# Kernel tuning notes

Measured on AMD Instinct MI355X. Metric: run time of the kernel, lower is better.

The kernel has to match this reference:

```python
import math
import jax
import jax.numpy as jnp
from jax import lax
import numpy as np

D_MODEL = 2048
BATCH = 2
SEQ = 16384
DEPTH = 2

HEAD_DIM = 64
NSA_HEADS = 16
NSA_KV_HEADS = 2
NSA_HPG = NSA_HEADS // NSA_KV_HEADS
CMP_LEN = 32
CMP_STRIDE = 16
CMP_HIDDEN = 128
SLC_BLOCK = 64
N_SELECT = 16
NSA_WINDOW = 512
FORCE_BONUS = 1e4
SWA_HEADS = 16
SWA_KV_HEADS = 2
SWA_HPG = SWA_HEADS // SWA_KV_HEADS
SWA_WINDOW = 128
REL_BUCKETS = 32
REL_EXACT = 16
REL_MAX_DIST = 2048
PEER_HEADS = 8
PEER_NKEYS = 128
PEER_EXPERTS = PEER_NKEYS * PEER_NKEYS
PEER_QDIM = 256
PEER_TOPK = 16
PEER_CHUNK = 128

Q_BLOCK = 128
NEG = -1e30
RMS_EPS = 1e-6
NSA_Q_W = NSA_HEADS * HEAD_DIM
NSA_KV_W = NSA_KV_HEADS * HEAD_DIM
NSA_GATE_W = NSA_HEADS * 3
SWA_Q_W = SWA_HEADS * HEAD_DIM
SWA_KV_W = SWA_KV_HEADS * HEAD_DIM
MIX_WIDTH = NSA_Q_W + SWA_Q_W
PROJ_SPLITS = (NSA_Q_W, NSA_KV_W, NSA_KV_W, NSA_KV_W, NSA_KV_W, NSA_KV_W, NSA_KV_W, NSA_GATE_W, SWA_Q_W, SWA_KV_W, SWA_KV_W)
PROJ_WIDTH = sum(PROJ_SPLITS)
SLC_OFFSETS = (-1, 0, 1, 2, 3)
SLC_WEIGHTS = (1.0, 2.0, 2.0, 2.0, 1.0)


def rmsnorm(x, g):
    xf = x.astype(jnp.float32)
    y = xf * lax.rsqrt(jnp.mean(xf * xf, axis=-1, keepdims=True) + RMS_EPS)
    return (y * g.astype(jnp.float32)).astype(x.dtype)


def rel_bucket(dist):
    d = jnp.maximum(dist, 0)
    n_log = REL_BUCKETS - REL_EXACT
    large = REL_EXACT + (jnp.log(jnp.maximum(d, 1).astype(jnp.float32) / REL_EXACT)
                         / math.log(REL_MAX_DIST / REL_EXACT) * n_log).astype(jnp.int32)
    large = jnp.minimum(large, REL_BUCKETS - 1)
    return jnp.where(d < REL_EXACT, d, large)


def masked_softmax(logits, valid):
    p = jax.nn.softmax(jnp.where(valid, logits, NEG), axis=-1)
    return jnp.where(valid, p, 0.0)


def compress(k, pos, w1, w2):
    B, S, G, Dh = k.shape
    chunks = k.reshape(B, S // CMP_STRIDE, CMP_STRIDE, G, Dh)
    blocks = jnp.concatenate([chunks[:, :-1], chunks[:, 1:]], axis=2)
    blocks = blocks + pos[None, None, :, None, :]
    flat = jnp.moveaxis(blocks, 3, 2).reshape(B, blocks.shape[1], G, CMP_LEN * Dh)
    return jax.nn.gelu(flat @ w1) @ w2


def hybrid_mixer(xn, w_in, cmp_pos_k, cmp_w1_k, cmp_w2_k, cmp_pos_v, cmp_w1_v, cmp_w2_v,
                 sinks, rel_bias, w_out):
    B, S, _ = xn.shape
    f32 = jnp.float32
    GA, GB = NSA_KV_HEADS, SWA_KV_HEADS
    NS = S // SLC_BLOCK
    n_sel = min(N_SELECT, NS)
    scale = HEAD_DIM ** -0.5
    offs = [int(c) for c in np.cumsum(PROJ_SPLITS)[:-1]]
    (q_a, kc, vc, ks, vs, kw, vw, gate_a, q_b, k_b, v_b) = jnp.split(xn @ w_in, offs, axis=-1)

    q_a = q_a.reshape(B, S, GA, NSA_HPG, HEAD_DIM)
    q_b = q_b.reshape(B, S, GB, SWA_HPG, HEAD_DIM)
    gate_a = jax.nn.sigmoid(gate_a).reshape(B, S, GA, NSA_HPG, 3)
    kc_c = compress(kc.reshape(B, S, GA, HEAD_DIM), cmp_pos_k, cmp_w1_k, cmp_w2_k)
    vc_c = compress(vc.reshape(B, S, GA, HEAD_DIM), cmp_pos_v, cmp_w1_v, cmp_w2_v)
    n_cmp = kc_c.shape[1]
    cmp_end = jnp.arange(n_cmp) * CMP_STRIDE + CMP_LEN - 1
    ks_blk = ks.reshape(B, NS, SLC_BLOCK, GA, HEAD_DIM).transpose(0, 3, 1, 2, 4)
    vs_blk = vs.reshape(B, NS, SLC_BLOCK, GA, HEAD_DIM).transpose(0, 3, 1, 2, 4)
    pad_a = ((0, 0), (NSA_WINDOW, 0), (0, 0), (0, 0))
    kw_pad = jnp.pad(kw.reshape(B, S, GA, HEAD_DIM), pad_a)
    vw_pad = jnp.pad(vw.reshape(B, S, GA, HEAD_DIM), pad_a)
    pad_b = ((0, 0), (SWA_WINDOW, 0), (0, 0), (0, 0))
    kb_pad = jnp.pad(k_b.reshape(B, S, GB, HEAD_DIM), pad_b)
    vb_pad = jnp.pad(v_b.reshape(B, S, GB, HEAD_DIM), pad_b)

    bias_a = rel_bias[:, :NSA_HEADS].reshape(REL_BUCKETS, GA, NSA_HPG).astype(f32)
    bias_b = rel_bias[:, NSA_HEADS:].reshape(REL_BUCKETS, GB, SWA_HPG).astype(f32)
    sink = sinks.astype(f32).reshape(1, GB, SWA_HPG, 1, 1)
    b_idx = jnp.arange(B)[:, None, None, None]
    g_idx = jnp.arange(GA)[None, :, None, None]
    blk_ids = jnp.arange(NS)
    slc_tok = jnp.arange(SLC_BLOCK)

    def token_bias(table, dist):
        return table[rel_bucket(dist)].transpose(2, 3, 0, 1)

    def query_block(i):
        q0 = i * Q_BLOCK
        pos_q = q0 + jnp.arange(Q_BLOCK)
        qa = lax.dynamic_slice_in_dim(q_a, q0, Q_BLOCK, axis=1)
        dt = qa.dtype

        dist_c = pos_q[:, None] - cmp_end[None, :]
        lg_c = jnp.einsum('bqghd,bcgd->bghqc', qa, kc_c, preferred_element_type=f32) * scale
        p_cmp = masked_softmax(lg_c + token_bias(bias_a, dist_c), dist_c >= 0)
        o_cmp = jnp.einsum('bghqc,bcgd->bqghd', p_cmp.astype(dt), vc_c)

        imp = jnp.pad(p_cmp.sum(axis=2), ((0, 0), (0, 0), (0, 0), (1, 1)))
        imp_s = jnp.zeros(imp.shape[:-1] + (NS,), f32)
        for r, w in zip(SLC_OFFSETS, SLC_WEIGHTS):
            imp_s = imp_s + w * imp[..., r + 1: r + 2 + 4 * (NS - 1): 4]
        cb = pos_q[:, None] // SLC_BLOCK
        j = blk_ids[None, :]
        forced = (j == 0) | (j == cb) | (j == cb - 1)
        score = jnp.where(j > cb, NEG, imp_s + jnp.where(forced, FORCE_BONUS, 0.0))
        _, sel = lax.top_k(score, n_sel)
        ks_g = ks_blk[b_idx, g_idx, sel].reshape(B, GA, Q_BLOCK, n_sel * SLC_BLOCK, HEAD_DIM)
        vs_g = vs_blk[b_idx, g_idx, sel].reshape(B, GA, Q_BLOCK, n_sel * SLC_BLOCK, HEAD_DIM)
        kpos = (sel[..., None] * SLC_BLOCK + slc_tok).reshape(B, GA, Q_BLOCK, n_sel * SLC_BLOCK)
        dist_s = pos_q[:, None] - kpos
        bias_s = jnp.moveaxis(bias_a[rel_bucket(dist_s), g_idx], -1, 2)
        lg_s = jnp.einsum('bqghd,bgqkd->bghqk', qa, ks_g, preferred_element_type=f32) * scale
        p_s = masked_softmax(lg_s + bias_s, (dist_s >= 0)[:, :, None])
        o_slc = jnp.einsum('bghqk,bgqkd->bqghd', p_s.astype(dt), vs_g)

        La = Q_BLOCK + NSA_WINDOW
        kwin = lax.dynamic_slice_in_dim(kw_pad, q0, La, axis=1)
        vwin = lax.dynamic_slice_in_dim(vw_pad, q0, La, axis=1)
        kpos_w = q0 - NSA_WINDOW + jnp.arange(La)
        dist_w = pos_q[:, None] - kpos_w[None, :]
        valid_w = (dist_w >= 0) & (dist_w < NSA_WINDOW) & (kpos_w[None, :] >= 0)
        lg_w = jnp.einsum('bqghd,blgd->bghql', qa, kwin, preferred_element_type=f32) * scale
        p_w = masked_softmax(lg_w + token_bias(bias_a, dist_w), valid_w)
        o_win = jnp.einsum('bghql,blgd->bqghd', p_w.astype(dt), vwin)

        g = lax.dynamic_slice_in_dim(gate_a, q0, Q_BLOCK, axis=1)
        o_a = g[..., 0:1] * o_cmp + g[..., 1:2] * o_slc + g[..., 2:3] * o_win

        qb = lax.dynamic_slice_in_dim(q_b, q0, Q_BLOCK, axis=1)
        Lb = Q_BLOCK + SWA_WINDOW
        kbw = lax.dynamic_slice_in_dim(kb_pad, q0, Lb, axis=1)
        vbw = lax.dynamic_slice_in_dim(vb_pad, q0, Lb, axis=1)
        kpos_b = q0 - SWA_WINDOW + jnp.arange(Lb)
        dist_b = pos_q[:, None] - kpos_b[None, :]
        valid_b = (dist_b >= 0) & (dist_b < SWA_WINDOW) & (kpos_b[None, :] >= 0)
        lg_b = jnp.einsum('bqghd,blgd->bghql', qb, kbw, preferred_element_type=f32) * scale
        lg_b = jnp.where(valid_b, lg_b + token_bias(bias_b, dist_b), NEG)
        m = jnp.maximum(lg_b.max(axis=-1, keepdims=True), sink)
        e = jnp.exp(lg_b - m)
        p_b = e / (e.sum(axis=-1, keepdims=True) + jnp.exp(sink - m))
        o_b = jnp.einsum('bghql,blgd->bqghd', p_b.astype(dt), vbw)

        return jnp.concatenate([o_a.reshape(B, Q_BLOCK, NSA_Q_W),
                                o_b.reshape(B, Q_BLOCK, SWA_Q_W)], axis=-1)

    out = lax.map(query_block, jnp.arange(S // Q_BLOCK))
    out = out.transpose(1, 0, 2, 3).reshape(B, S, MIX_WIDTH)
    return out @ w_out


def peer(xn, wq, subkeys, u, v):
    B, S, D = xn.shape
    T = B * S
    xt = xn.reshape(T, D)
    q = (xt @ wq).reshape(T, PEER_HEADS, 2, PEER_QDIM // 2).astype(jnp.float32)
    s1 = jnp.einsum('thd,nd->thn', q[:, :, 0], subkeys[0].astype(jnp.float32))
    s2 = jnp.einsum('thd,nd->thn', q[:, :, 1], subkeys[1].astype(jnp.float32))
    v1, i1 = lax.top_k(s1, PEER_TOPK)
    v2, i2 = lax.top_k(s2, PEER_TOPK)
    cand = (v1[..., :, None] + v2[..., None, :]).reshape(T, PEER_HEADS, PEER_TOPK * PEER_TOPK)
    sc, ci = lax.top_k(cand, PEER_TOPK)
    e1 = jnp.take_along_axis(i1, ci // PEER_TOPK, axis=-1)
    e2 = jnp.take_along_axis(i2, ci % PEER_TOPK, axis=-1)
    idx = e1 * PEER_NKEYS + e2
    gate = jax.nn.softmax(sc, axis=-1).astype(xn.dtype)
    n_ch = T // PEER_CHUNK

    def chunk(args):
        xc, ic, gc = args
        h = jax.nn.gelu(jnp.einsum('cd,chkd->chk', xc, u[ic]))
        return jnp.einsum('chk,chkd->cd', gc * h, v[ic])

    out = lax.map(chunk, (xt.reshape(n_ch, PEER_CHUNK, D),
                          idx.reshape(n_ch, PEER_CHUNK, PEER_HEADS, PEER_TOPK),
                          gate.reshape(n_ch, PEER_CHUNK, PEER_HEADS, PEER_TOPK)))
    return out.reshape(B, S, D)


def setup_inputs(seed: int = 0) -> dict:
    key = jax.random.key(seed)
    ks = jax.random.split(key, 18)

    def nrm(k, shape, s):
        return jax.random.normal(k, shape, jnp.float32) * s

    return {
        'x': nrm(ks[0], (BATCH, SEQ, D_MODEL), 1.0),
        'attn_norm': 1.0 + nrm(ks[1], (DEPTH, D_MODEL), 0.02),
        'w_in': nrm(ks[2], (DEPTH, D_MODEL, PROJ_WIDTH), D_MODEL ** -0.5),
        'cmp_pos_k': nrm(ks[3], (DEPTH, CMP_LEN, HEAD_DIM), 0.1),
        'cmp_w1_k': nrm(ks[4], (DEPTH, CMP_LEN * HEAD_DIM, CMP_HIDDEN), (CMP_LEN * HEAD_DIM) ** -0.5),
        'cmp_w2_k': nrm(ks[5], (DEPTH, CMP_HIDDEN, HEAD_DIM), CMP_HIDDEN ** -0.5),
        'cmp_pos_v': nrm(ks[6], (DEPTH, CMP_LEN, HEAD_DIM), 0.1),
        'cmp_w1_v': nrm(ks[7], (DEPTH, CMP_LEN * HEAD_DIM, CMP_HIDDEN), (CMP_LEN * HEAD_DIM) ** -0.5),
        'cmp_w2_v': nrm(ks[8], (DEPTH, CMP_HIDDEN, HEAD_DIM), CMP_HIDDEN ** -0.5),
        'sinks': nrm(ks[9], (DEPTH, SWA_HEADS), 0.5),
        'w_out': nrm(ks[10], (DEPTH, MIX_WIDTH, D_MODEL), MIX_WIDTH ** -0.5),
        'ffn_norm': 1.0 + nrm(ks[11], (DEPTH, D_MODEL), 0.02),
        'peer_wq': nrm(ks[12], (DEPTH, D_MODEL, PEER_HEADS * PEER_QDIM), D_MODEL ** -0.5),
# ... rest of the reference not shown
```

## Files before the change

### kernel.hip

```cpp
#include <hip/hip_runtime.h>
#include <cstdio>
#include <cstdint>
__device__ __forceinline__ int opaque_tid() { int t = threadIdx.x; asm volatile("" : "+v"(t)); return t; }
namespace pg8 {
#define PG8_LAS __attribute__((address_space(3)))
typedef unsigned short bf16_t;
typedef short bf16x8 __attribute__((ext_vector_type(8)));
typedef float f32x4 __attribute__((ext_vector_type(4)));
typedef unsigned u32x4 __attribute__((ext_vector_type(4)));
constexpr int BM = 256, BK = 64, HALF = 128, HTB = HALF * BK * 2  , STAGE_BYTES = 8 * HTB, NXCD = 8, WGM = 8;

__host__ __device__ __forceinline__ int lds_byte(int r, int c) { const int st = (r >> 4) * 2 + (c >> 5), rr = r & 15, cc = c & 31, ob = rr * 64 + cc * 2; return st * 1024 + (ob ^ (((ob >> 9) & 1) << 5)); }
__host__ __device__ __forceinline__ void stage_rc(int b, int& R, int& C) { const int st = b / 1024, sb = b % 1024, swz = sb ^ (((sb >> 9) & 1) << 5); R = (st >> 1) * 16 + swz / 64; C = (st & 1) * 32 + (swz % 64) / 2; }
__host__ __device__ __forceinline__ int perm32(int rho) { const int n = rho >> 4, i = rho & 15; return 8 * (i >> 2) + 4 * n + (i & 3); }

struct Unit { int pm, pn; };
struct Gemm { const bf16_t* A; const bf16_t* Bt; int M, N, K; };

struct StaticOrder {
    int nM, nN, nwg, G, c;
    __host__ __device__ void init(int M, int N, int G_, int c_) { nM = M / BM; nN = N / BM; nwg = nM * nN; G = G_; c = c_; }
    __host__ __device__ bool next(int i, Unit& u) const {
        const long L = (long)i * G + c; if (L >= nwg) return false;
        int wgid = (int)L; { const int q = nwg / NXCD, r = nwg % NXCD, xcd = wgid % NXCD, off = wgid / NXCD; wgid = (xcd < r ? xcd * (q + 1) : r * (q + 1) + (xcd - r) * q) + off; }
// ... 802 lines not shown
            if (sub == 0) nsel[tq] = n;
        }
        LDS_WAIT();
        {
            const int hh = lane & 15, qd = lane >> 4, hd = hh & 7;
            const LAS float* bias_s = bias + (g * 8 + hd) * 32;
            const float b31s = bias_s[31];

#pragma unroll 1
            for (int qi = 0; qi < 4; ++qi) {
                const int qp = q0 + qi;
                const bf16_t* pr = Pb + (size_t)qp * NP;
                bf16x8 qf[2];
#pragma unroll
                for (int kk = 0; kk < 2; ++kk) qf[kk] = *(const bf16x8*)(pr + C_QA + (g * 8 + hd) * 64 + kk * 32 + qd * 8);
                float qs2 = sumsq8(qf[0]) + sumsq8(qf[1]); qs2 += __shfl_xor(qs2, 16); qs2 += __shfl_xor(qs2, 32);
                const float m = sqrtf(qs2) * knS + bmaxA; float l = 0.f;
                const bool lowc = hh < 8;
                const bf16x8 zero8 = {0, 0, 0, 0, 0, 0, 0, 0};
                bf16x8 qlo[2], qhi[2];
#pragma unroll
                for (int kk = 0; kk < 2; ++kk) { qlo[kk] = lowc ? qf[kk] : zero8; qhi[kk] = lowc ? zero8 : qf[kk]; }
                const int hs = hh >> 3;
                f32x4 o[4];
#pragma unroll
                for (int dt = 0; dt < 4; ++dt) o[dt] = (f32x4){0.f, 0.f, 0.f, 0.f};
                const int ns = __builtin_amdgcn_readfirstlane(nsel[qi]);
                int jb = __builtin_amdgcn_readfirstlane(sel[qi * 16]);
                bf16x8 ka[4][2];
#pragma unroll
                for (int t = 0; t < 4; ++t)
#pragma unroll
                    for (int kk = 0; kk < 2; ++kk) ka[t][kk] = *(const bf16x8*)(ksf + (size_t)jb * 4096 + ((t * 2 + kk) * 64 + lane) * 8);
#pragma unroll 1
                for (int k = 0; k < ns; ++k) {
                    bf16x8 va[2][4], kn[4][2];
#pragma unroll
                    for (int j = 0; j < 2; ++j)
#pragma unroll
                        for (int dt = 0; dt < 4; ++dt) va[j][dt] = *(const bf16x8*)(vst + (size_t)jb * 4096 + ((j * 4 + dt) * 64 + lane) * 8);
                    const int jn = __builtin_amdgcn_readfirstlane(sel[qi * 16 + (k + 1 < ns ? k + 1 : k)]);
#pragma unroll
                    for (int t = 0; t < 4; ++t)
#pragma unroll
                        for (int kk = 0; kk < 2; ++kk) kn[t][kk] = *(const bf16x8*)(ksf + (size_t)jn * 4096 + ((t * 2 + kk) * 64 + lane) * 8);
                    f32x4 s[2];
#pragma unroll
                    for (int u = 0; u < 2; ++u) {
                        s[u] = (f32x4){0.f, 0.f, 0.f, 0.f};
#pragma unroll
                        for (int kk = 0; kk < 2; ++kk) { s[u] = MFMA16(ka[2 * u][kk], qlo[kk], s[u]); s[u] = MFMA16(ka[2 * u + 1][kk], qhi[kk], s[u]); }
                    }
                    if (qp - (jb * 64 + 63) >= 1513) {
                        const float cst = b31s - m;
#pragma unroll
                        for (int u = 0; u < 2; ++u)
#pragma unroll
                            for (int r = 0; r < 4; ++r) s[u][r] = s[u][r] * SC2 + cst;
                    } else {
#pragma unroll
                        for (int u = 0; u < 2; ++u)
#pragma unroll
                            for (int r = 0; r < 4; ++r) {
                                const int dist = qp - (jb * 64 + 16 * (2 * u + hs) + 4 * qd + r);
                                const float bb = bias_s[rel_bucket(dist < 0 ? 0 : dist)];
                                s[u][r] = dist >= 0 ? s[u][r] * SC2 + (bb - m) : NEGF;
                            }
                    }
                    float sum = 0.f;
#pragma unroll
                    for (int u = 0; u < 2; ++u)
#pragma unroll
                        for (int r = 0; r < 4; ++r) { const float p = ex2(s[u][r]); s[u][r] = p; sum += p; }
                    l += sum;
                    {
                        const bf16x8 p8 = pack8(s[0][0], s[0][1], s[0][2], s[0][3], s[1][0], s[1][1], s[1][2], s[1][3]);
                        const bf16x8 plo = lowc ? p8 : zero8, phi = lowc ? zero8 : p8;
#pragma unroll
                        for (int dt = 0; dt < 4; ++dt) { o[dt] = MFMA16(va[0][dt], plo, o[dt]); o[dt] = MFMA16(va[1][dt], phi, o[dt]); }
                    }
                    jb = jn;
#pragma unroll
                    for (int t = 0; t < 4; ++t)
#pragma unroll
                        for (int kk = 0; kk < 2; ++kk) ka[t][kk] = kn[t][kk];
                }
                float lt = l + __shfl_xor(l, 16); lt += __shfl_xor(lt, 32); lt += __shfl_xor(lt, 8);
#pragma unroll
                for (int dt = 0; dt < 4; ++dt)
#pragma unroll
                    for (int r = 0; r < 4; ++r) o[dt][r] += __shfl_xor(o[dt][r], 8);
                const float gt1 = sigmoidf_(bf2f(Pb[(size_t)qp * NP + C_GATE + (g * 8 + hd) * 3 + 1]));
                const float inv = lt > 0.f ? gt1 / lt : 0.f;
                if (hh < 8) {
#pragma unroll
                    for (int dt = 0; dt < 4; ++dt)
#pragma unroll
                        for (int r = 0; r < 4; ++r) olds[(qi * 8 + hh) * 65 + 16 * dt + 4 * qd + r] += o[dt][r] * inv;
                }
            }
        }
        LDS_WAIT();
        {
            int lw = lane; asm volatile("" : "+v"(lw));
            const int c = lw & 31, hi = lw >> 5, h = c & 7, qpos = q0 + (c >> 3);
            const size_t mrow = (size_t)(b * S + qpos);
            const bf16_t* prow = P + mrow * NP;
            const float gt2 = sigmoidf_(bf2f(prow[C_GATE + (g * 8 + h) * 3 + 2]));
            bf16x8 qfw[4];
#pragma unroll
            for (int kk = 0; kk < 4; ++kk) qfw[kk] = *(const bf16x8*)(prow + C_QA + (g * 8 + h) * 64 + kk * 16 + hi * 8);
            float qnW; { float qn2 = sumsq8(qfw[0]) + sumsq8(qfw[1]) + sumsq8(qfw[2]) + sumsq8(qfw[3]); qn2 += __shfl_xor(qn2, 32); qnW = sqrtf(qn2); }
            float m = qnW * knW + bmaxA, l = 0.f;
            f32x16 o0, o1;
#pragma unroll
            for (int r = 0; r < 16; ++r) { o0[r] = 0.f; o1[r] = 0.f; }
            window_branch<512>(kwf, vwt, lw, qfw, lutW + h * LUTW_STRIDE + 32, q0, qpos, c, hi, m, l, o0, o1);
            const float lt = l + __shfl_xor(l, 32), inv = lt > 0.f ? gt2 / lt : 0.f;
            bf16_t* orow = O + mrow * D + (g * 8 + h) * 64;
#pragma unroll
            for (int dt = 0; dt < 2; ++dt)
#pragma unroll
                for (int q4 = 0; q4 < 4; ++q4) {
                    const f32x16& oo = dt ? o1 : o0;
                    const int d0 = dt * 32 + 8 * q4 + 4 * hi;
                    const float e0 = oo[4 * q4] * inv + olds[c * 65 + d0], e1 = oo[4 * q4 + 1] * inv + olds[c * 65 + d0 + 1];
                    const float e2 = oo[4 * q4 + 2] * inv + olds[c * 65 + d0 + 2], e3 = oo[4 * q4 + 3] * inv + olds[c * 65 + d0 + 3];
                    u32x2 w; w.x = pk2(e0, e1); w.y = pk2(e2, e3);
                    *(u32x2*)(orow + d0) = w;
                }
        }
        LDS_WAIT();
    }
}

DI unsigned ordf(float f) { const unsigned u = __builtin_bit_cast(unsigned, f); return (u & 0x80000000u) ? ~u : (u | 0x80000000u); }
DI float unordf(unsigned k) { const unsigned u = (k & 0x80000000u) ? (k & 0x7fffffffu) : ~k; return __builtin_bit_cast(float, u); }

DI void peer_half_topk(const bf16_t* qrow  , const bf16_t* subk  , int hi, int lane, LAS unsigned* ltop) {
    unsigned keys[64];
    asm volatile("" : "+v"(subk));
#pragma unroll
    for (int rt = 0; rt < 4; ++rt) {
        f32x16 acc;
#pragma unroll
        for (int r = 0; r < 16; ++r) acc[r] = 0.f;
#pragma unroll
        for (int kk = 0; kk < 8; ++kk) {
            const bf16x8 af = *(const bf16x8*)(subk + (size_t)(rt * 32) * 128 + kk * 16);
            const bf16x8 bf = *(const bf16x8*)(qrow + kk * 16);
            acc = MFMA32(af, bf, acc);
        }
#pragma unroll
        for (int r = 0; r < 16; ++r) { const int n = rt * 32 + crow(r, hi); keys[rt * 16 + r] = (ordf(acc[r]) & ~0x7Fu) | (unsigned)(127 - n); }
    }
#pragma unroll 1
    for (int k = 0; k < 16; ++k) {
        unsigned mx = keys[0];
#pragma unroll
        for (int i = 1; i < 64; ++i) mx = mx > keys[i] ? mx : keys[i];
        const unsigned om = (unsigned)__shfl_xor((int)mx, 32);
        mx = mx > om ? mx : om;
        ltop[k * 64 + lane] = mx;
#pragma unroll
        for (int i = 0; i < 64; ++i) keys[i] = keys[i] == mx ? 0u : keys[i];
    }
}

DI void phase_peer_select(const Args& a, int layer, LAS unsigned char* lds) {
    const int tid = opaque_tid(), lane = tid & 63, wave = tid >> 6;
    const int gw = blockIdx.x * 8 + wave, NGW = gridDim.x * 8;
    unsigned char* ws = a.ws;
    const bf16_t* Q2 = (const bf16_t*)(ws + WS_Q2);
    const bf16_t* subk = (const bf16_t*)(ws + WS_SUBK) + (size_t)layer * 2 * 128 * 128;
    int* IDX = (int*)(ws + WS_IDX);
    float* GATE = (float*)(ws + WS_GATE);
    LAS unsigned* lt1 = (LAS unsigned*)(lds + wave * 8192);
    LAS unsigned* lt2 = lt1 + 1024;
    const int c = lane & 31, hi = lane >> 5, tl = c >> 3, h = c & 7;
#pragma unroll 1
    for (int unit = gw; unit < M / 4; unit += NGW) {
        const size_t m = (size_t)unit * 4 + tl;
        const bf16_t* qrow = Q2 + m * D + h * 256 + hi * 8;
        peer_half_topk(qrow, subk + (size_t)c * 128 + hi * 8, hi, lane, lt1);
        peer_half_topk(qrow + 128, subk + 128 * 128 + (size_t)c * 128 + hi * 8, hi, lane, lt2);
        LDS_WAIT();
        unsigned t1[16], t2[16];
#pragma unroll
        for (int i = 0; i < 16; ++i) { t1[i] = lt1[i * 64 + lane]; t2[i] = lt2[i * 64 + lane]; }
        unsigned ck[16][16];
#pragma unroll
        for (int x = 0; x < 16; ++x)
#pragma unroll
            for (int y = 0; y < 16; ++y)
                if ((x + 1) * (y + 1) <= 16) ck[x][y] = (ordf(unordf(t1[x] & ~0x7Fu) + unordf(t2[y] & ~0x7Fu)) & ~0xFFu) | (unsigned)(255 - (x * 16 + y));
        const float scmax = unordf(ck[0][0] & ~0xFFu);
        int* ip = IDX + m * 128 + h * 16; float* gp = GATE + m * 128 + h * 16;
        float sum = 0.f;
#pragma unroll 1
        for (int k = 0; k < 16; ++k) {
            unsigned mx = 0u;
#pragma unroll
            for (int x = 0; x < 16; ++x)
#pragma unroll
                for (int y = 0; y < 16; ++y)
                    if ((x + 1) * (y + 1) <= 16) mx = mx > ck[x][y] ? mx : ck[x][y];
#pragma unroll
            for (int x = 0; x < 16; ++x)
#pragma unroll
                for (int y = 0; y < 16; ++y)
                    if ((x + 1) * (y + 1) <= 16) ck[x][y] = ck[x][y] == mx ? 0u : ck[x][y];
            const int ci = 255 - (int)(mx & 0xFFu);
            const int e = (int)(127u - (lt1[(ci >> 4) * 64 + lane] & 0x7Fu)) * 128 + (int)(127u - (lt2[(ci & 15) * 64 + lane] & 0x7Fu));
            const float ek = __expf(unordf(mx & ~0xFFu) - scmax);
            sum += ek;
            if (hi == 0) { ip[k] = e; gp[k] = ek; }
        }
        if (hi == 0) ((float*)(ws + WS_GSUM))[m * 8 + h] = 1.f / sum;
        LDS_WAIT();
    }
}

#define FP8_LO(w) __builtin_amdgcn_cvt_pk_f32_fp8((int)(w), false)
#define FP8_HI(w) __builtin_amdgcn_cvt_pk_f32_fp8((int)(w), true)
DI float dot16(const float (&x)[32], int o, const u32x4 w) {
    const f32x2 a0 = FP8_LO(w.x), a1 = FP8_HI(w.x), a2 = FP8_LO(w.y), a3 = FP8_HI(w.y), a4 = FP8_LO(w.z), a5 = FP8_HI(w.z), a6 = FP8_LO(w.w), a7 = FP8_HI(w.w);
    return (x[o + 0] * a0.x + x[o + 1] * a0.y + x[o + 2] * a1.x + x[o + 3] * a1.y) + (x[o + 4] * a2.x + x[o + 5] * a2.y + x[o + 6] * a3.x + x[o + 7] * a3.y)
         + (x[o + 8] * a4.x + x[o + 9] * a4.y + x[o + 10] * a5.x + x[o + 11] * a5.y) + (x[o + 12] * a6.x + x[o + 13] * a6.y + x[o + 14] * a7.x + x[o + 15] * a7.y);
}
DI float dot16p(const u32x4 xa, const u32x4 xb, const u32x4 w) {
    const f32x2 a0 = FP8_LO(w.x), a1 = FP8_HI(w.x), a2 = FP8_LO(w.y), a3 = FP8_HI(w.y), a4 = FP8_LO(w.z), a5 = FP8_HI(w.z), a6 = FP8_LO(w.w), a7 = FP8_HI(w.w);
    return (bflo(xa.x) * a0.x + bfhi(xa.x) * a0.y + bflo(xa.y) * a1.x + bfhi(xa.y) * a1.y) + (bflo(xa.z) * a2.x + bfhi(xa.z) * a2.y + bflo(xa.w) * a3.x + bfhi(xa.w) * a3.y)
         + (bflo(xb.x) * a4.x + bfhi(xb.x) * a4.y + bflo(xb.y) * a5.x + bfhi(xb.y) * a5.y) + (bflo(xb.z) * a6.x + bfhi(xb.z) * a6.y + bflo(xb.w) * a7.x + bfhi(xb.w) * a7.y);
}
DI void axpy16(float (&acc)[32], int o, float g, const u32x4 w) {
    const f32x2 a0 = FP8_LO(w.x), a1 = FP8_HI(w.x), a2 = FP8_LO(w.y), a3 = FP8_HI(w.y), a4 = FP8_LO(w.z), a5 = FP8_HI(w.z), a6 = FP8_LO(w.w), a7 = FP8_HI(w.w);
    acc[o + 0] += g * a0.x; acc[o + 1] += g * a0.y; acc[o + 2] += g * a1.x; acc[o + 3] += g * a1.y; acc[o + 4] += g * a2.x; acc[o + 5] += g * a2.y; acc[o + 6] += g * a3.x; acc[o + 7] += g * a3.y;
    acc[o + 8] += g * a4.x; acc[o + 9] += g * a4.y; acc[o + 10] += g * a5.x; acc[o + 11] += g * a5.y; acc[o + 12] += g * a6.x; acc[o + 13] += g * a6.y; acc[o + 14] += g * a7.x; acc[o + 15] += g * a7.y;
}
DI void gat_load8(const unsigned char* base, int idlo, int idhi, int g4, unsigned lo16, u32x4 (&buf)[8]) {
    const int ids = g4 < 16 ? idlo : idhi, e0 = (g4 & 15) * 4;
#pragma unroll
    for (int j = 0; j < 4; ++j) { const unsigned of = (unsigned)__shfl(ids, e0 + j) * (unsigned)D + lo16; buf[2 * j] = *(const u32x4*)(base + of); buf[2 * j + 1] = *(const u32x4*)(base + of + 1024u); }
}
DI float dots4(const u32x4 (&xp)[4], const u32x4 b0, const u32x4 b1, const u32x4 b2, const u32x4 b3, const u32x4 b4, const u32x4 b5, const u32x4 b6, const u32x4 b7, int lane) {
    const float d0 = dot16p(xp[0], xp[1], b0) + dot16p(xp[2], xp[3], b1); __builtin_amdgcn_sched_barrier(0);
    const float d1 = dot16p(xp[0], xp[1], b2) + dot16p(xp[2], xp[3], b3); __builtin_amdgcn_sched_barrier(0);
    const float d2 = dot16p(xp[0], xp[1], b4) + dot16p(xp[2], xp[3], b5); __builtin_amdgcn_sched_barrier(0);
    const float d3 = dot16p(xp[0], xp[1], b6) + dot16p(xp[2], xp[3], b7); __builtin_amdgcn_sched_barrier(0);
    const bool p1 = lane & 1, p2 = lane & 2;
    const float b0s = (p1 ? d1 : d0) + __shfl_xor(p1 ? d0 : d1, 1);
    const float b1s = (p1 ? d3 : d2) + __shfl_xor(p1 ? d2 : d3, 1);
    float cs = (p2 ? b1s : b0s) + __shfl_xor(p2 ? b0s : b1s, 2);
    cs += __shfl_xor(cs, 4); cs += __shfl_xor(cs, 8); cs += __shfl_xor(cs, 16); cs += __shfl_xor(cs, 32);
    return cs;
}
DI void phase_peer_u(const Args& a, int layer) {
    const int tid = opaque_tid(), lane = tid & 63, wave = tid >> 6;
    const int gw = blockIdx.x * 8 + wave, NGW = gridDim.x * 8;
    unsigned char* ws = a.ws;
    const bf16_t* XN = (const bf16_t*)(ws + WS_XN);
    const unsigned char* U = ws + WS_U + (size_t)layer * NEXP * D;
    const unsigned lo16 = (unsigned)lane * 16u;
    const int* IDX = (const int*)(ws + WS_IDX);
    float* GATE = (float*)(ws + WS_GATE);
    const float* GSUM = (const float*)(ws + WS_GSUM);
    int m = gw;
    if (m < M) {
        int idA = IDX[(size_t)m * 128 + lane], idB = IDX[(size_t)m * 128 + 64 + lane];
        u32x4 xp[4];
#pragma unroll
        for (int q = 0; q < 4; ++q) xp[q] = *(const u32x4*)(XN + (size_t)m * D + (q >> 1) * 1024 + lane * 16 + (q & 1) * 8);
        u32x4 cur[8];
        gat_load8(U, idA, idB, 0, lo16, cur);
#pragma unroll 1
        for (; m < M; m += NGW) {
            const int mn = m + NGW < M ? m + NGW : m;
            const int idAn = IDX[(size_t)mn * 128 + lane], idBn = IDX[(size_t)mn * 128 + 64 + lane];
            u32x4 xpn[4];
#pragma unroll
            for (int q = 0; q < 4; ++q) xpn[q] = *(const u32x4*)(XN + (size_t)mn * D + (q >> 1) * 1024 + lane * 16 + (q & 1) * 8);
            const float glA = GATE[(size_t)m * 128 + lane] * GSUM[(size_t)m * 8 + (lane >> 4)] * (1.f / V_SCALE);
            const float glB = GATE[(size_t)m * 128 + 64 + lane] * GSUM[(size_t)m * 8 + 4 + (lane >> 4)] * (1.f / V_SCALE);
            float ghA = 0.f, ghB = 0.f;
            const float rstdu = __builtin_bit_cast(float, __builtin_amdgcn_readfirstlane(__builtin_bit_cast(int, rsqrtf(wave_sum(lane < 32 ? ((const float*)(ws + WS_RSS))[((size_t)layer * M + m) * 32 + lane] : 0.f) * (1.f / D) + 1e-6f) * (1.f / U_SCALE))));
#pragma unroll 1
            for (int g4 = 0; g4 < 32; ++g4) {
                u32x4 nxt[8];
                if (g4 < 31) gat_load8(U, idA, idB, g4 + 1, lo16, nxt); else gat_load8(U, idAn, idBn, 0, lo16, nxt);
                const float c0 = dots4(xp, cur[0], cur[1], cur[2], cur[3], cur[4], cur[5], cur[6], cur[7], lane);
                const float hv = gelu_tanh(c0 * rstdu);
                const bool mine = (lane >> 2) == (g4 & 15);
                if (g4 < 16) ghA = mine ? hv * glA : ghA; else ghB = mine ? hv * glB : ghB;
#pragma unroll
                for (int j = 0; j < 8; ++j) cur[j] = nxt[j];
            }
            GATE[(size_t)m * 128 + lane] = ghA; GATE[(size_t)m * 128 + 64 + lane] = ghB;
            idA = idAn; idB = idBn;
#pragma unroll
            for (int q = 0; q < 4; ++q) xp[q] = xpn[q];
        }
    }
}
DI void phase_peer_v(const Args& a, int layer) {
    const int tid = opaque_tid(), lane = tid & 63, wave = tid >> 6;
    const int gw = blockIdx.x * 8 + wave, NGW = gridDim.x * 8;
    unsigned char* ws = a.ws;
    const unsigned char* V = ws + WS_V + (size_t)layer * NEXP * D;
    const unsigned lo16 = (unsigned)lane * 16u;
    const int* IDX = (const int*)(ws + WS_IDX);
    const float* GH = (const float*)(ws + WS_GATE);
    int m = gw;
    if (m < M) {
        int idA = IDX[(size_t)m * 128 + lane], idB = IDX[(size_t)m * 128 + 64 + lane];
        u32x4 cur[8];
        gat_load8(V, idA, idB, 0, lo16, cur);
#pragma unroll 1
        for (; m < M; m += NGW) {
            const int mn = m + NGW < M ? m + NGW : m;
            const int idAn = IDX[(size_t)mn * 128 + lane], idBn = IDX[(size_t)mn * 128 + 64 + lane];
            const float ghA = GH[(size_t)m * 128 + lane], ghB = GH[(size_t)m * 128 + 64 + lane];
            float acc[32];
#pragma unroll
            for (int i = 0; i < 32; ++i) acc[i] = 0.f;
#pragma unroll 1
            for (int g4 = 0; g4 < 32; ++g4) {
                u32x4 nxt[8];
                if (g4 < 31) gat_load8(V, idA, idB, g4 + 1, lo16, nxt); else gat_load8(V, idAn, idBn, 0, lo16, nxt);
                const float ghs = g4 < 16 ? ghA : ghB;
#pragma unroll
                for (int j = 0; j < 4; ++j) { const float gv = __shfl(ghs, (g4 & 15) * 4 + j); axpy16(acc, 0, gv, cur[2 * j]); axpy16(acc, 16, gv, cur[2 * j + 1]); __builtin_amdgcn_sched_barrier(0); }
#pragma unroll
                for (int j = 0; j < 8; ++j) cur[j] = nxt[j];
            }
            idA = idAn; idB = idBn;
            float ss = 0.f;
#pragma unroll
            for (int q = 0; q < 4; ++q) {
                const f32x4* hp = (const f32x4*)(a.out + (size_t)m * D + (q >> 1) * 1024 + lane * 16 + (q & 1) * 8);
                const f32x4 h0 = hp[0], h1 = hp[1];
                acc[q * 8 + 0] += h0.x; acc[q * 8 + 1] += h0.y; acc[q * 8 + 2] += h0.z; acc[q * 8 + 3] += h0.w;
                acc[q * 8 + 4] += h1.x; acc[q * 8 + 5] += h1.y; acc[q * 8 + 6] += h1.z; acc[q * 8 + 7] += h1.w;
#pragma unroll
                for (int e = 0; e < 8; ++e) ss += acc[q * 8 + e] * acc[q * 8 + e];
                __builtin_amdgcn_sched_barrier(0);
            }
            const float rstd = rsqrtf(wave_sum(ss) * (1.f / D) + 1e-6f);
            const float* gn = layer + 1 < NLAYER ? a.attn_norm + (size_t)(layer + 1) * D : a.final_norm;
            asm volatile("" : "+s"(gn));
#pragma unroll
            for (int q = 0; q < 4; ++q) {
                const int col = (q >> 1) * 1024 + lane * 16 + (q & 1) * 8;
                const f32x4 g0 = *(const f32x4*)(gn + col), g1 = *(const f32x4*)(gn + col + 4);
                f32x4 h0, h1;
                h0.x = acc[q * 8 + 0]; h0.y = acc[q * 8 + 1]; h0.z = acc[q * 8 + 2]; h0.w = acc[q * 8 + 3];
                h1.x = acc[q * 8 + 4]; h1.y = acc[q * 8 + 5]; h1.z = acc[q * 8 + 6]; h1.w = acc[q * 8 + 7];
                const f32x4 y0 = h0 * rstd * g0, y1 = h1 * rstd * g1;
                f32x4* hp = (f32x4*)(a.out + (size_t)m * D + col);
                if (layer + 1 < NLAYER) {
                    hp[0] = h0; hp[1] = h1;
                    u32x4 w; w.x = pk2(y0.x, y0.y); w.y = pk2(y0.z, y0.w); w.z = pk2(y1.x, y1.y); w.w = pk2(y1.z, y1.w);
                    *(u32x4*)((bf16_t*)(ws + WS_XN) + (size_t)m * D + col) = w;
                } else { hp[0] = y0; hp[1] = y1; }
                __builtin_amdgcn_sched_barrier(0);
            }
        }
    }
}

constexpr size_t WS_BAR = 95 * MiB;
#define XB_TMO      128
#define XB_XCNT(j)  (256  + 64 * (j))
#define XB_XSUB(j)  (1280 + 64 * (j))
#define XB_XGEN(j)  (2304 + 64 * (j))
#define XB_TOP      3328
#define XB_TOPGEN   3392
#define XCD_BAR_WORDS 3456
#define XB_SPIN_CAP (1u << 18)

__device__ __forceinline__ unsigned xb_ld(unsigned* p)              { return __hip_atomic_load(p, __ATOMIC_RELAXED, __HIP_MEMORY_SCOPE_AGENT); }
__device__ __forceinline__ unsigned xb_add(unsigned* p, unsigned v) { return __hip_atomic_fetch_add(p, v, __ATOMIC_RELAXED, __HIP_MEMORY_SCOPE_AGENT); }
__device__ __forceinline__ unsigned xb_xcc_id() { return (unsigned)__builtin_amdgcn_s_getreg((3 << 11) | 20) & 0xFu; }
#define XB_SPIN(cond, bar) do { unsigned _sp = 0; while (cond) { __builtin_amdgcn_s_sleep(1); \
    if ((++_sp & 255u) == 0u) { if (xb_ld(&(bar)[XB_TMO])) break; if (_sp > XB_SPIN_CAP) { atomicAdd(&(bar)[XB_TMO], 1u); break; } } } } while (0)

struct XcdBarrier {
    unsigned* bar; unsigned x;
    volatile LAS unsigned* st;
};

__device__ __forceinline__ XcdBarrier xcd_barrier_post(unsigned* bar, volatile LAS unsigned* st) {
    XcdBarrier b; b.bar = bar; b.x = xb_xcc_id(); b.st = st;
    if (threadIdx.x == 0) (void)xb_add(&bar[XB_XCNT(b.x)], 1u);
    return b;
}
__device__ __forceinline__ void xcd_barrier_complete(unsigned* bar, unsigned x, unsigned& nloc, unsigned& nx) {
    const unsigned G = gridDim.x * gridDim.y * gridDim.z;
    unsigned sum, cnt, mine, sp = 0u;
    for (;;) {
        sum = 0u; cnt = 0u; mine = 0u;
#pragma unroll
        for (unsigned j = 0; j < 16; ++j) { const unsigned c = xb_ld(&bar[XB_XCNT(j)]); sum += c; cnt += (c > 0u) ? 1u : 0u; mine = (j == x) ? c : mine; }
        if (sum == G) break;
        __builtin_amdgcn_s_sleep(1);
        if ((++sp & 255u) == 0u) { if (xb_ld(&bar[XB_TMO])) break; if (sp > XB_SPIN_CAP) { atomicAdd(&bar[XB_TMO], 1u); break; } }
    }
    nloc = mine > 0u ? mine : 1u; nx = cnt > 0u ? cnt : 1u;
}

__device__ __forceinline__ void xcd_barrier(const XcdBarrier& b) {
    asm volatile("s_waitcnt vmcnt(0)" ::: "memory");
    __syncthreads();
    if (threadIdx.x == 0) {
        unsigned* bar = b.bar;
        __builtin_amdgcn_s_waitcnt(0);
        unsigned nloc = b.st[0], nx = b.st[1];
        if (nloc == 0u) { xcd_barrier_complete(bar, b.x, nloc, nx); b.st[0] = nloc; b.st[1] = nx; }
        const unsigned old = xb_add(&bar[XB_XSUB(b.x)], 1u);
        const unsigned gen = old / nloc;
        if (old + 1u == (gen + 1u) * nloc) {
            __builtin_amdgcn_fence(__ATOMIC_RELEASE, "agent");
            asm volatile("s_waitcnt vmcnt(0)" ::: "memory");
            const unsigned og = xb_add(&bar[XB_TOP], 1u);
            const unsigned tg = og / nx;
            if (og + 1u == (tg + 1u) * nx) xb_add(&bar[XB_TOPGEN], 1u);
            else XB_SPIN(xb_ld(&bar[XB_TOPGEN]) == tg, bar);
            __builtin_amdgcn_fence(__ATOMIC_ACQUIRE, "agent");
            xb_add(&bar[XB_XGEN(b.x)], 1u);
            asm volatile("s_waitcnt vmcnt(0)" ::: "memory");
        } else {
            XB_SPIN(xb_ld(&bar[XB_XGEN(b.x)]) == gen, bar);
            __builtin_amdgcn_fence(__ATOMIC_ACQUIRE, "agent");
            asm volatile("s_waitcnt vmcnt(0)" ::: "memory");
        }
    }
    __syncthreads();
}

constexpr int NPHASE = 22, PH_PER_LAYER = 10;
template <int KIND>
DI void run_phase(const Args& a, int layer, LAS unsigned char* lds) {
    unsigned char* ws = a.ws;
    if constexpr (KIND == 0) { phase_prologue(a, lds); phase_rms_bf16(a.x, a.attn_norm, (bf16_t*)(ws + WS_XN)); }
    if constexpr (KIND == 1) phase_rms_bf16(layer == 0 ? a.x : a.out, a.attn_norm + (size_t)layer * D, (bf16_t*)(ws + WS_XN));
    if constexpr (KIND == 2 || KIND == 7) {
        const bool inproj = KIND == 2;
        const int N = inproj ? C_GATE : D, ldw = inproj ? NP : D;
        pg8::Gemm g{(const bf16_t*)(ws + WS_XN), (const bf16_t*)(ws + (inproj ? WS_WIN : WS_WQ)) + (size_t)layer * ldw * D, M, N, D};
        pg8::StaticOrder So; So.init(M, N, (int)gridDim.x, (int)blockIdx.x);
        EpiBf16RS E{(bf16_t*)(ws + (inproj ? WS_P : WS_Q2)), ldw, inproj ? nullptr : (const float*)(ws + WS_RSS) + (size_t)layer * M * 32};
        pg8::gemm_phase<EpiBf16RS, pg8::StaticOrder, true, true>(lds, g, So, E);
    }
    if constexpr (KIND == 3) phase_prep(a, layer, lds);
    if constexpr (KIND == 4) phase_attn(a, layer, lds);
    if constexpr (KIND == 5) {
        pg8::Gemm g{(const bf16_t*)(ws + WS_O), (const bf16_t*)(ws + WS_WOUT) + (size_t)layer * D * D, M, D, D};
        pg8::StaticOrder So; So.init(M, D, (int)gridDim.x, (int)blockIdx.x);
        EpiResid E{layer == 0 ? a.x : a.out, a.out, D, (bf16_t*)(ws + WS_XN), (float*)(ws + WS_RSS) + (size_t)layer * M * 32};
        pg8::gemm_phase<EpiResid, pg8::StaticOrder, true, true>(lds, g, So, E);
    }
    if constexpr (KIND == 6) phase_rms_bf16(a.out, a.ffn_norm + (size_t)layer * D, (bf16_t*)(ws + WS_XN));
    if constexpr (KIND == 8) phase_peer_select(a, layer, lds);
    if constexpr (KIND == 9) phase_peer_u(a, layer);
    if constexpr (KIND == 14) phase_peer_v(a, layer);
    if constexpr (KIND == 10) phase_rms_final(a.out, a.final_norm);
}

#ifndef MK_PER_PHASE
#define MK_PER_PHASE 0
#endif

#if MK_PER_PHASE
template <int KIND>
__global__ void __launch_bounds__(NTHREADS, 2) k_phase(Args a, int layer) {
    extern __shared__ __attribute__((aligned(16))) unsigned char lds_raw[];
    run_phase<KIND>(a, layer, (LAS unsigned char*)lds_raw);
}
template <int KIND> static void launch_phase(const Args& a, int layer, int grid, hipStream_t stream) {
    static bool attr = false;
    if (!attr) { (void)hipFuncSetAttribute((const void*)k_phase<KIND>, hipFuncAttributeMaxDynamicSharedMemorySize, LDS_BYTES); attr = true; }
    hipLaunchKernelGGL(k_phase<KIND>, dim3(grid), dim3(NTHREADS), LDS_BYTES, stream, a, layer);
}
#else
__global__ void __launch_bounds__(NTHREADS, 2) hybrid_fwd(Args a) {
    extern __shared__ __attribute__((aligned(16))) unsigned char lds_raw[];
    LAS unsigned char* lds = (LAS unsigned char*)lds_raw;
    volatile LAS unsigned* bst = (volatile LAS unsigned*)(lds + LDS_BYTES - 16);
    if (threadIdx.x < 4) bst[threadIdx.x] = 0u;
    __syncthreads();
    const XcdBarrier xbar = xcd_barrier_post((unsigned*)(a.ws + WS_BAR), bst);
    bool first_seam = true;
#pragma unroll 1
    for (int ph = a.ph_lo; ph < a.ph_hi; ++ph) {
        if (ph == NPHASE - 1 || ph == 1 + PH_PER_LAYER || ph == 1 || ph == 6 || ph == 6 + PH_PER_LAYER) continue;
        if (ph == 0) run_phase<0>(a, 0, lds);
        else if (ph == NPHASE - 1) run_phase<10>(a, 0, lds);
        else {
            const int layer = (ph - 1) / PH_PER_LAYER, k = (ph - 1) % PH_PER_LAYER;
            if (k == 0) run_phase<1>(a, layer, lds);
            else if (k == 1) run_phase<2>(a, layer, lds);
            else if (k == 2) run_phase<3>(a, layer, lds);
            else if (k == 3) run_phase<4>(a, layer, lds);
            else if (k == 4) run_phase<5>(a, layer, lds);
            else if (k == 5) run_phase<6>(a, layer, lds);
            else if (k == 6) run_phase<7>(a, layer, lds);
            else if (k == 7) run_phase<8>(a, layer, lds);
            else if (k == 8) run_phase<9>(a, layer, lds);
            else run_phase<14>(a, layer, lds);
        }
        if (ph + 1 < a.ph_hi) { if (first_seam) { cg::this_grid().sync(); first_seam = false; } else xcd_barrier(xbar); }
    }
}
#endif

extern "C" void kernel_launch(void* const* d_in, const int* in_sizes, int n_in, void* d_out, int out_size, void* d_ws, size_t ws_size, hipStream_t stream) {
    static int grid = 0;
    if (grid == 0) {
        if (n_in != 18 || out_size != M * D || ws_size < WS_END) { fprintf(stderr, "kernel_launch: unexpected shapes (n_in %d, out %d, ws %zu)\n", n_in, out_size, ws_size); grid = -1; return; }
        int dev = 0, cus = 0;
        if (hipGetDevice(&dev) != hipSuccess || hipDeviceGetAttribute(&cus, hipDeviceAttributeMultiprocessorCount, dev) != hipSuccess) { grid = -1; return; }
#if !MK_PER_PHASE
        if (hipFuncSetAttribute((const void*)hybrid_fwd, hipFuncAttributeMaxDynamicSharedMemorySize, LDS_BYTES) != hipSuccess) { fprintf(stderr, "kernel_launch: hipFuncSetAttribute failed\n"); grid = -1; return; }
        int per_cu = 0;
        if (hipOccupancyMaxActiveBlocksPerMultiprocessor(&per_cu, (const void*)hybrid_fwd, NTHREADS, LDS_BYTES) != hipSuccess || per_cu < 1) fprintf(stderr, "kernel_launch: occupancy query says %d\n", per_cu);
        (void)hipGetLastError();
#endif
        grid = cus;
    }
    if (grid < 0) return;
    Args a{};
    a.x = (const float*)d_in[0]; a.attn_norm = (const float*)d_in[1]; a.w_in = (const float*)d_in[2]; a.cmp_pos_k = (const float*)d_in[3];
    a.cmp_w1_k = (const float*)d_in[4]; a.cmp_w2_k = (const float*)d_in[5]; a.cmp_pos_v = (const float*)d_in[6]; a.cmp_w1_v = (const float*)d_in[7];
    a.cmp_w2_v = (const float*)d_in[8]; a.sinks = (const float*)d_in[9]; a.w_out = (const float*)d_in[10]; a.ffn_norm = (const float*)d_in[11];
    a.peer_wq = (const float*)d_in[12]; a.peer_subkeys = (const float*)d_in[13]; a.peer_u = (const float*)d_in[14]; a.peer_v = (const float*)d_in[15];
    a.rel_bias = (const float*)d_in[16]; a.final_norm = (const float*)d_in[17];
    a.out = (float*)d_out; a.ws = (unsigned char*)d_ws;
    a.ph_lo = 0; a.ph_hi = NPHASE;
#if MK_PER_PHASE
    launch_phase<0>(a, 0, grid, stream);
    for (int l = 0; l < NLAYER; ++l) {
        launch_phase<2>(a, l, grid, stream); launch_phase<3>(a, l, grid, stream);
        launch_phase<4>(a, l, grid, stream); launch_phase<5>(a, l, grid, stream);
        launch_phase<7>(a, l, grid, stream); launch_phase<8>(a, l, grid, stream); launch_phase<9>(a, l, grid, stream); launch_phase<14>(a, l, grid, stream);
    }
#else
    (void)hipMemsetAsync((unsigned char*)d_ws + WS_BAR, 0, 16384, stream);
    void* args[] = {&a};
    const hipError_t e = hipLaunchCooperativeKernel((const void*)hybrid_fwd, dim3(grid), dim3(NTHREADS), args, LDS_BYTES, stream);
    if (e != hipSuccess) fprintf(stderr, "kernel_launch: cooperative launch failed: %s (grid %d)\n", hipGetErrorString(e), grid);
#endif
}
```

Before: 9.858 ms.

## Split PEER value gather-accumulate into two column-half phases

The PEER down-projection phase now runs as two grid phases, one per 1024-column half of D_MODEL. Each wave accumulates only 16 columns with 8 gathered expert rows per step, which halves accumulator registers and shrinks the working set of expert rows touched per phase. The second half reloads the first half's residual to compute the RMS norm and write normalized outputs. This costs an extra grid barrier, a second pass over the index and gate arrays, and more load instructions per byte.

```diff
diff --git a/kernel.hip b/kernel.hip
--- a/kernel.hip
+++ b/kernel.hip
@@ -1128,11 +1128,21 @@
         }
     }
 }
-DI void phase_peer_v(const Args& a, int layer) {
+DI void gat_loadh(const unsigned char* base, int idlo, int idhi, int g8, unsigned lo16, u32x4 (&buf)[8]) {
+    const int ids = g8 < 8 ? idlo : idhi, e0 = (g8 & 7) * 8;
+#pragma unroll
+    for (int j = 0; j < 8; ++j) buf[j] = *(const u32x4*)(base + ((unsigned)__shfl(ids, e0 + j) * (unsigned)D + lo16));
+}
+DI void axpy16h(float (&acc)[16], float g, const u32x4 w) {
+    const f32x2 a0 = FP8_LO(w.x), a1 = FP8_HI(w.x), a2 = FP8_LO(w.y), a3 = FP8_HI(w.y), a4 = FP8_LO(w.z), a5 = FP8_HI(w.z), a6 = FP8_LO(w.w), a7 = FP8_HI(w.w);
+    acc[0] += g * a0.x; acc[1] += g * a0.y; acc[2] += g * a1.x; acc[3] += g * a1.y; acc[4] += g * a2.x; acc[5] += g * a2.y; acc[6] += g * a3.x; acc[7] += g * a3.y;
+    acc[8] += g * a4.x; acc[9] += g * a4.y; acc[10] += g * a5.x; acc[11] += g * a5.y; acc[12] += g * a6.x; acc[13] += g * a6.y; acc[14] += g * a7.x; acc[15] += g * a7.y;
+}
+DI void phase_peer_v(const Args& a, int layer, int ci) {
     const int tid = opaque_tid(), lane = tid & 63, wave = tid >> 6;
     const int gw = blockIdx.x * 8 + wave, NGW = gridDim.x * 8;
     unsigned char* ws = a.ws;
-    const unsigned char* V = ws + WS_V + (size_t)layer * NEXP * D;
+    const unsigned char* V = ws + WS_V + (size_t)layer * NEXP * D + ci * 1024;
     const unsigned lo16 = (unsigned)lane * 16u;
     const int* IDX = (const int*)(ws + WS_IDX);
     const float* GH = (const float*)(ws + WS_GATE);
@@ -1140,55 +1150,56 @@
     if (m < M) {
         int idA = IDX[(size_t)m * 128 + lane], idB = IDX[(size_t)m * 128 + 64 + lane];
         u32x4 cur[8];
-        gat_load8(V, idA, idB, 0, lo16, cur);
+        gat_loadh(V, idA, idB, 0, lo16, cur);
 #pragma unroll 1
         for (; m < M; m += NGW) {
             const int mn = m + NGW < M ? m + NGW : m;
             const int idAn = IDX[(size_t)mn * 128 + lane], idBn = IDX[(size_t)mn * 128 + 64 + lane];
             const float ghA = GH[(size_t)m * 128 + lane], ghB = GH[(size_t)m * 128 + 64 + lane];
-            float acc[32];
-#pragma unroll
-            for (int i = 0; i < 32; ++i) acc[i] = 0.f;
-#pragma unroll 1
-            for (int g4 = 0; g4 < 32; ++g4) {
+            float acc[16];
+#pragma unroll
+            for (int i = 0; i < 16; ++i) acc[i] = 0.f;
+#pragma unroll 1
+            for (int g8 = 0; g8 < 16; ++g8) {
                 u32x4 nxt[8];
-                if (g4 < 31) gat_load8(V, idA, idB, g4 + 1, lo16, nxt); else gat_load8(V, idAn, idBn, 0, lo16, nxt);
-                const float ghs = g4 < 16 ? ghA : ghB;
-#pragma unroll
-                for (int j = 0; j < 4; ++j) { const float gv = __shfl(ghs, (g4 & 15) * 4 + j); axpy16(acc, 0, gv, cur[2 * j]); axpy16(acc, 16, gv, cur[2 * j + 1]); __builtin_amdgcn_sched_barrier(0); }
+                if (g8 < 15) gat_loadh(V, idA, idB, g8 + 1, lo16, nxt); else gat_loadh(V, idAn, idBn, 0, lo16, nxt);
+                const float ghs = g8 < 8 ? ghA : ghB;
+#pragma unroll
+                for (int j = 0; j < 8; ++j) { const float gv = __shfl(ghs, (g8 & 7) * 8 + j); axpy16h(acc, gv, cur[j]); if (j & 1) __builtin_amdgcn_sched_barrier(0); }
 #pragma unroll
                 for (int j = 0; j < 8; ++j) cur[j] = nxt[j];
             }
             idA = idAn; idB = idBn;
+            float* hrow = a.out + (size_t)m * D;
+            const int col = ci * 1024 + lane * 16;
             float ss = 0.f;
 #pragma unroll
-            for (int q = 0; q < 4; ++q) {
-                const f32x4* hp = (const f32x4*)(a.out + (size_t)m * D + (q >> 1) * 1024 + lane * 16 + (q & 1) * 8);
-                const f32x4 h0 = hp[0], h1 = hp[1];
-                acc[q * 8 + 0] += h0.x; acc[q * 8 + 1] += h0.y; acc[q * 8 + 2] += h0.z; acc[q * 8 + 3] += h0.w;
-                acc[q * 8 + 4] += h1.x; acc[q * 8 + 5] += h1.y; acc[q * 8 + 6] += h1.z; acc[q * 8 + 7] += h1.w;
-#pragma unroll
-                for (int e = 0; e < 8; ++e) ss += acc[q * 8 + e] * acc[q * 8 + e];
-                __builtin_amdgcn_sched_barrier(0);
-            }
-            const float rstd = rsqrtf(wave_sum(ss) * (1.f / D) + 1e-6f);
-            const float* gn = layer + 1 < NLAYER ? a.attn_norm + (size_t)(layer + 1) * D : a.final_norm;
-            asm volatile("" : "+s"(gn));
-#pragma unroll
-            for (int q = 0; q < 4; ++q) {
-                const int col = (q >> 1) * 1024 + lane * 16 + (q & 1) * 8;
-                const f32x4 g0 = *(const f32x4*)(gn + col), g1 = *(const f32x4*)(gn + col + 4);
-                f32x4 h0, h1;
-                h0.x = acc[q * 8 + 0]; h0.y = acc[q * 8 + 1]; h0.z = acc[q * 8 + 2]; h0.w = acc[q * 8 + 3];
-                h1.x = acc[q * 8 + 4]; h1.y = acc[q * 8 + 5]; h1.z = acc[q * 8 + 6]; h1.w = acc[q * 8 + 7];
-                const f32x4 y0 = h0 * rstd * g0, y1 = h1 * rstd * g1;
-                f32x4* hp = (f32x4*)(a.out + (size_t)m * D + col);
-                if (layer + 1 < NLAYER) {
-                    hp[0] = h0; hp[1] = h1;
-                    u32x4 w; w.x = pk2(y0.x, y0.y); w.y = pk2(y0.z, y0.w); w.z = pk2(y1.x, y1.y); w.w = pk2(y1.z, y1.w);
-                    *(u32x4*)((bf16_t*)(ws + WS_XN) + (size_t)m * D + col) = w;
-                } else { hp[0] = y0; hp[1] = y1; }
-                __builtin_amdgcn_sched_barrier(0);
+            for (int q = 0; q < 4; ++q) { const f32x4 h = *(const f32x4*)(hrow + col + 4 * q);
+                acc[4 * q] += h.x; acc[4 * q + 1] += h.y; acc[4 * q + 2] += h.z; acc[4 * q + 3] += h.w; }
+            if (ci == 0) {
+#pragma unroll
+                for (int q = 0; q < 4; ++q) { f32x4 h; h.x = acc[4 * q]; h.y = acc[4 * q + 1]; h.z = acc[4 * q + 2]; h.w = acc[4 * q + 3]; *(f32x4*)(hrow + col + 4 * q) = h; }
+            } else {
+                f32x4 ho[4];
+#pragma unroll
+                for (int q = 0; q < 4; ++q) { ho[q] = *(const f32x4*)(hrow + lane * 16 + 4 * q); ss += (ho[q].x * ho[q].x + ho[q].y * ho[q].y) + (ho[q].z * ho[q].z + ho[q].w * ho[q].w); }
+#pragma unroll
+                for (int i = 0; i < 16; ++i) ss += acc[i] * acc[i];
+                const float rstd = rsqrtf(wave_sum(ss) * (1.f / D) + 1e-6f);
+                const float* gn = layer + 1 < NLAYER ? a.attn_norm + (size_t)(layer + 1) * D : a.final_norm;
+                asm volatile("" : "+s"(gn));
+                bf16_t* xrow = (bf16_t*)(ws + WS_XN) + (size_t)m * D;
+#pragma unroll
+                for (int q = 0; q < 4; ++q) {
+                    const f32x4 g0 = *(const f32x4*)(gn + lane * 16 + 4 * q), g1 = *(const f32x4*)(gn + col + 4 * q);
+                    f32x4 h1; h1.x = acc[4 * q]; h1.y = acc[4 * q + 1]; h1.z = acc[4 * q + 2]; h1.w = acc[4 * q + 3];
+                    const f32x4 y0 = ho[q] * rstd * g0, y1 = h1 * rstd * g1;
+                    if (layer + 1 < NLAYER) {
+                        *(f32x4*)(hrow + col + 4 * q) = h1;
+                        u32x2 w0; w0.x = pk2(y0.x, y0.y); w0.y = pk2(y0.z, y0.w); *(u32x2*)(xrow + lane * 16 + 4 * q) = w0;
+                        u32x2 w1; w1.x = pk2(y1.x, y1.y); w1.y = pk2(y1.z, y1.w); *(u32x2*)(xrow + col + 4 * q) = w1;
+                    } else { *(f32x4*)(hrow + lane * 16 + 4 * q) = y0; *(f32x4*)(hrow + col + 4 * q) = y1; }
+                }
             }
         }
     }
@@ -1263,9 +1274,9 @@
     __syncthreads();
 }
 
-constexpr int NPHASE = 22, PH_PER_LAYER = 10;
+constexpr int NPHASE = 24, PH_PER_LAYER = 11;
 template <int KIND>
-DI void run_phase(const Args& a, int layer, LAS unsigned char* lds) {
+DI void run_phase(const Args& a, int layer, LAS unsigned char* lds, int aux = 0) {
     unsigned char* ws = a.ws;
     if constexpr (KIND == 0) { phase_prologue(a, lds); phase_rms_bf16(a.x, a.attn_norm, (bf16_t*)(ws + WS_XN)); }
     if constexpr (KIND == 1) phase_rms_bf16(layer == 0 ? a.x : a.out, a.attn_norm + (size_t)layer * D, (bf16_t*)(ws + WS_XN));
@@ -1288,7 +1299,7 @@
     if constexpr (KIND == 6) phase_rms_bf16(a.out, a.ffn_norm + (size_t)layer * D, (bf16_t*)(ws + WS_XN));
     if constexpr (KIND == 8) phase_peer_select(a, layer, lds);
     if constexpr (KIND == 9) phase_peer_u(a, layer);
-    if constexpr (KIND == 14) phase_peer_v(a, layer);
+    if constexpr (KIND == 14) phase_peer_v(a, layer, aux);
     if constexpr (KIND == 10) phase_rms_final(a.out, a.final_norm);
 }
 
@@ -1332,7 +1343,7 @@
             else if (k == 6) run_phase<7>(a, layer, lds);
             else if (k == 7) run_phase<8>(a, layer, lds);
             else if (k == 8) run_phase<9>(a, layer, lds);
-            else run_phase<14>(a, layer, lds);
+            else run_phase<14>(a, layer, lds, k - 9);
         }
         if (ph + 1 < a.ph_hi) { if (first_seam) { cg::this_grid().sync(); first_seam = false; } else xcd_barrier(xbar); }
     }
```

After: 9.789 ms. About the same (-0.7%).
